# Optimization experiments

Measured on AMD Instinct MI355X. Metric: run time of the kernel, lower is better.

Reference implementation:

```python
"""One inference step (DEPTH layers) of a hybrid causal decoder trunk: HGRN2 gated linear
recurrence (state expansion) in parallel with a chunked causal gMLP spatial-gating mixer,
merged by per-channel sigmoid gates, followed by a gated ConvFFN; sandwich RMSNorm on every sub-layer.

Inputs:
  x_prompt       (BATCH, SEQ, D_MODEL)       new sequences, positions 0..SEQ-1
  x_sample       (DEC_BATCH, DEC_SEQ, D_MODEL) new tokens at positions PAST_LEN..PAST_LEN+DEC_SEQ-1
  state_hgrn     (DEPTH, DEC_BATCH, H_A, DK_A, DV_A)   HGRN2 recurrent matrix state after PAST_LEN tokens
  cache_ffn_conv (DEPTH, DEC_BATCH, CONV_W-1, 2*D_FF)  last CONV_W-1 up-projected FFN rows
  weights (stacked over DEPTH; lb_param has DEPTH+1 rows)
Output tuple:
  (y_prompt          (BATCH, SEQ, D_MODEL),
   y_sample          (DEC_BATCH, DEC_SEQ, D_MODEL),
   new_state_hgrn_prompt (DEPTH, BATCH, H_A, DK_A, DV_A),
   new_state_hgrn_sample (DEPTH, DEC_BATCH, H_A, DK_A, DV_A),
   new_conv_prompt   (DEPTH, BATCH, CONV_W-1, 2*D_FF),
   new_conv_sample   (DEPTH, DEC_BATCH, CONV_W-1, 2*D_FF),
   new_gmlp_v_sample (DEPTH, DEC_BATCH, DEC_SEQ, D_B))   normalised v rows of the chunk opened at PAST_LEN
"""
import jax, jax.numpy as jnp
from jax import lax
import numpy as np

D_MODEL = 1024
BATCH = 8
SEQ = 2048
DEPTH = 1
DEC_BATCH = 128
DEC_SEQ = 4

H_A = 8
DK_A = 128
DV_A = 64
D_QA = H_A * DK_A
D_VA = H_A * DV_A
HGRN_CHUNK = 64
H_B = 4
CH_B = 128
D_B = H_B * CH_B
CHUNK = 128
D_FF = 2816
CONV_W = 3
EPS = 1e-6

SIZES = (D_QA, D_QA, D_VA, D_VA, D_B, D_B, D_MODEL, D_MODEL)
D_IN = sum(SIZES)
SPLIT_IDX = tuple(int(s) for s in np.cumsum(SIZES)[:-1])


def rms_norm(x, g):
    xf = x.astype(jnp.float32)
    y = xf * lax.rsqrt(jnp.mean(xf * xf, axis=-1, keepdims=True) + EPS)
    return (y * g.astype(jnp.float32)).astype(x.dtype)


def layer_norm(x, g, b):
    xf = x.astype(jnp.float32)
    mu = jnp.mean(xf, axis=-1, keepdims=True)
    xc = xf - mu
    y = xc * lax.rsqrt(jnp.mean(xc * xc, axis=-1, keepdims=True) + EPS)
    return (y * g.astype(jnp.float32) + b.astype(jnp.float32)).astype(x.dtype)


def hgrn2_chunk(S, q, k, i, logf):
    C = q.shape[-2]
    b = jnp.cumsum(logf, axis=-2)
    causal = jnp.tril(jnp.ones((C, C), dtype=bool))
    diff = b[..., :, None, :] - b[..., None, :, :]
    decay = jnp.exp(jnp.where(causal[:, :, None], diff, -jnp.inf))
    scores = jnp.einsum('bhtk,bhtsk,bhsk->bhts', q, decay, k)
    o = jnp.einsum('bhts,bhsv->bhtv', scores, i) + jnp.einsum('bhtk,bhkv->bhtv', q * jnp.exp(b), S)
    b_last = b[..., -1:, :]
    S_new = jnp.exp(b_last[..., 0, :])[..., None] * S + jnp.einsum('bhsk,bhsv->bhkv', k * jnp.exp(b_last - b), i)
    return S_new, o


def hgrn2_mixer(q, f_logit, i, S0, lb):
    B, L, _ = q.shape
    qf = jax.nn.silu(q.astype(jnp.float32))
    f = lb + (1.0 - lb) * jax.nn.sigmoid(f_logit.astype(jnp.float32))
    logf = jnp.log(f)
    k = 1.0 - f
    heads = lambda t, d: t.reshape(B, L, H_A, d).transpose(0, 2, 1, 3)
    qh, kh, lfh = heads(qf, DK_A), heads(k, DK_A), heads(logf, DK_A)
    ih = heads(i.astype(jnp.float32), DV_A)
    C = HGRN_CHUNK if L % HGRN_CHUNK == 0 else L
    nc = L // C
    to_chunks = lambda t: jnp.moveaxis(t.reshape(B, H_A, nc, C, t.shape[-1]), 2, 0)
    S_fin, o = lax.scan(lambda S, xs: hgrn2_chunk(S, *xs), S0.astype(jnp.float32),
                        (to_chunks(qh), to_chunks(kh), to_chunks(ih), to_chunks(lfh)))
    o = jnp.moveaxis(o, 0, 2).reshape(B, H_A, L, DV_A).transpose(0, 2, 1, 3)
    return o, S_fin


def chunk_spatial_gate(u, vn, w_s, b_s):
    B, L, _ = u.shape
    c = min(L, CHUNK)
    n = L // c
    vg = vn.reshape(B, n, c, H_B, CH_B)
    w = jnp.tril(w_s[:, :c, :c])
    s = jnp.einsum('gts,bnsgc->bntgc', w, vg) + b_s[:, :c].T[None, None, :, :, None]
    return u * s.reshape(B, L, D_B)


def decoder_layer(x, S0, conv_prev, lb, mix_pre_g, w_in, hgrn_norm_g, gmlp_ln_g, gmlp_ln_b, w_s, b_s,
                  w_pa, w_pb, w_o, mix_post_g, ffn_pre_g, w_up, conv_w, conv_b, w_down, ffn_post_g):
    B, L, _ = x.shape
    xn = rms_norm(x, mix_pre_g)
    z = xn @ w_in
    q, f_logit, i, og, u, v, ga, gb = jnp.split(z, SPLIT_IDX, axis=-1)
    oa, S_new = hgrn2_mixer(q, f_logit, i, S0, lb)
    oa = rms_norm(oa.astype(x.dtype), hgrn_norm_g) * jax.nn.silu(og.reshape(B, L, H_A, DV_A))
    oa = oa.reshape(B, L, D_VA)
    vn = layer_norm(jax.nn.gelu(v), gmlp_ln_g, gmlp_ln_b)
    ob = chunk_spatial_gate(jax.nn.gelu(u), vn, w_s, b_s)
    h = jax.nn.sigmoid(ga) * (oa @ w_pa) + jax.nn.sigmoid(gb) * (ob @ w_pb)
    x = x + rms_norm(h @ w_o, mix_post_g)
    xn = rms_norm(x, ffn_pre_g)
    up = xn @ w_up
    hp = jnp.concatenate([conv_prev.astype(up.dtype), up], axis=1)
    conv = conv_b + sum(conv_w[j] * hp[:, j:j + L] for j in range(CONV_W))
    gate, val = jnp.split(conv, 2, axis=-1)
    x = x + rms_norm((jax.nn.gelu(gate) * val) @ w_down, ffn_post_g)
    return x, S_new, hp[:, -(CONV_W - 1):], vn


def setup_inputs(seed: int = 0) -> dict:
    key = jax.random.key(seed)
    ks = jax.random.split(key, 24)
    nrm = lambda k, shape, s: jax.random.normal(k, shape, jnp.float32) * s
    gain = lambda k, shape: 1.0 + 0.05 * jax.random.normal(k, shape, jnp.float32)
    return {
        'x_prompt': nrm(ks[0], (BATCH, SEQ, D_MODEL), 1.0),
        'x_sample': nrm(ks[1], (DEC_BATCH, DEC_SEQ, D_MODEL), 1.0),
        'state_hgrn': nrm(ks[2], (DEPTH, DEC_BATCH, H_A, DK_A, DV_A), 0.5),
        'cache_ffn_conv': nrm(ks[3], (DEPTH, DEC_BATCH, CONV_W - 1, 2 * D_FF), 1.0),
        'lb_param': nrm(ks[4], (DEPTH + 1, D_QA), 0.1),
        'mix_pre_g': gain(ks[5], (DEPTH, D_MODEL)),
        'w_in': nrm(ks[6], (DEPTH, D_MODEL, D_IN), D_MODEL ** -0.5),
        'hgrn_norm_g': gain(ks[7], (DEPTH, DV_A)),
        'gmlp_ln_g': gain(ks[8], (DEPTH, D_B)),
        'gmlp_ln_b': nrm(ks[9], (DEPTH, D_B), 0.02),
        'w_s': nrm(ks[10], (DEPTH, H_B, CHUNK, CHUNK), CHUNK ** -0.5),
        'b_s': 1.0 + nrm(ks[11], (DEPTH, H_B, CHUNK), 0.1),
        'w_pa': nrm(ks[12], (DEPTH, D_VA, D_MODEL), D_VA ** -0.5),
        'w_pb': nrm(ks[13], (DEPTH, D_B, D_MODEL), D_B ** -0.5),
        'w_o': nrm(ks[14], (DEPTH, D_MODEL, D_MODEL), D_MODEL ** -0.5),
        'mix_post_g': gain(ks[15], (DEPTH, D_MODEL)),
        'ffn_pre_g': gain(ks[16], (DEPTH, D_MODEL)),
        'w_up': nrm(ks[17], (DEPTH, D_MODEL, 2 * D_FF), D_MODEL ** -0.5),
        'conv_w': nrm(ks[18], (DEPTH, CONV_W, 2 * D_FF), CONV_W ** -0.5),
        'conv_b': nrm(ks[19], (DEPTH, 2 * D_FF), 0.02),
        'w_down': nrm(ks[20], (DEPTH, D_FF, D_MODEL), D_FF ** -0.5),
        'ffn_post_g': gain(ks[21], (DEPTH, D_MODEL)),
    }


def reference(x_prompt, x_sample, state_hgrn, cache_ffn_conv, lb_param, mix_pre_g, w_in, hgrn_norm_g,
              gmlp_ln_g, gmlp_ln_b, w_s, b_s, w_pa, w_pb, w_o, mix_post_g, ffn_pre_g, w_up, conv_w,
              conv_b, w_down, ffn_post_g):
    lb_all = jnp.cumsum(jax.nn.softmax(lb_param.astype(jnp.float32), axis=0), axis=0)
    yp, ys = x_prompt, x_sample
    sp_l, ss_l, cp_l, cs_l, vs_l = [], [], [], [], []
    S_zero = jnp.zeros((x_prompt.shape[0], H_A, DK_A, DV_A), jnp.float32)
    conv_zero = jnp.zeros((x_prompt.shape[0], CONV_W - 1, 2 * D_FF), x_prompt.dtype)
    for l in range(DEPTH):
        w = (mix_pre_g[l], w_in[l], hgrn_norm_g[l], gmlp_ln_g[l], gmlp_ln_b[l], w_s[l], b_s[l],
             w_pa[l], w_pb[l], w_o[l], mix_post_g[l], ffn_pre_g[l], w_up[l], conv_w[l], conv_b[l],
             w_down[l], ffn_post_g[l])
        yp, sp, cp, _ = decoder_layer(yp, S_zero, conv_zero, lb_all[l], *w)
        ys, ss, cs, vs = decoder_layer(ys, state_hgrn[l], cache_ffn_conv[l], lb_all[l], *w)
        sp_l.append(sp); ss_l.append(ss); cp_l.append(cp); cs_l.append(cs); vs_l.append(vs)
    return (yp, ys, jnp.stack(sp_l), jnp.stack(ss_l), jnp.stack(cp_l), jnp.stack(cs_l), jnp.stack(vs_l))
```

## Files before the change

kernel.hip:

```cpp
#include <hip/hip_runtime.h>
#include <cstdio>
#include <cstdint>
namespace pg8 {
#define PG8_LAS __attribute__((address_space(3)))
typedef unsigned short bf16_t;
typedef short bf16x8 __attribute__((ext_vector_type(8)));
typedef float f32x4 __attribute__((ext_vector_type(4)));
typedef unsigned u32x4 __attribute__((ext_vector_type(4)));
constexpr int BM = 256, BK = 64, HALF = 128, HTB = HALF * BK * 2  , STAGE_BYTES = 8 * HTB, NXCD = 8, WGM = 8;

__host__ __device__ __forceinline__ int lds_byte(int r, int c) { const int st = (r >> 4) * 2 + (c >> 5), rr = r & 15, cc = c & 31, ob = rr * 64 + cc * 2; return st * 1024 + (ob ^ (((ob >> 9) & 1) << 5)); }
__host__ __device__ __forceinline__ void stage_rc(int b, int& R, int& C) { const int st = b / 1024, sb = b % 1024, swz = sb ^ (((sb >> 9) & 1) << 5); R = (st >> 1) * 16 + swz / 64; C = (st & 1) * 32 + (swz % 64) / 2; }
__host__ __device__ __forceinline__ int perm32(int rho) { const int n = rho >> 4, i = rho & 15; return 8 * (i >> 2) + 4 * n + (i & 3); }

struct Unit { int pm, pn; };
struct Gemm { const bf16_t* A; const bf16_t* Bt; int M, N, K, lda; };

struct StaticOrder {
    int nM, nN, nwg, G, c;
    __host__ __device__ void init(int M, int N, int G_, int c_) { nM = M / BM; nN = N / BM; nwg = nM * nN; G = G_; c = c_; }
    __host__ __device__ bool next(int i, Unit& u) const {
        const long L = (long)i * G + c; if (L >= nwg) return false;
        int wgid = (int)L; { const int q = nwg / NXCD, r = nwg % NXCD, xcd = wgid % NXCD, off = wgid / NXCD; wgid = (xcd < r ? xcd * (q + 1) : r * (q + 1) + (xcd - r) * q) + off; }
        const int nig = WGM * nN, gid = wgid / nig, fm = gid * WGM, gsz = (nM - fm) < WGM ? (nM - fm) : WGM;
        u.pm = fm + ((wgid % nig) % gsz); u.pn = (wgid % nig) / gsz; return true;
    }
    __device__ __forceinline__ void a_ready(const Unit&) const {}
    __device__ __forceinline__ void done(const Unit&) const {}
};

typedef __bf16 bf16x2_t __attribute__((ext_vector_type(2)));
typedef float f32x2_t __attribute__((ext_vector_type(2)));
__device__ __forceinline__ unsigned cvt_pk_bf16(float lo, float hi) { const f32x2_t v = {lo, hi}; const bf16x2_t b = __builtin_convertvector(v, bf16x2_t); return __builtin_bit_cast(unsigned, b); }
typedef float f32x2 __attribute__((ext_vector_type(2)));
__device__ __forceinline__ f32x2 gelu_pk(f32x2 v) {
    const f32x2 av = __builtin_elementwise_abs(v), d = av * 0.2316418882f + 1.0f;
    f32x2 t; t.x = __builtin_amdgcn_rcpf(d.x); t.y = __builtin_amdgcn_rcpf(d.y);
    f32x2 q = t * 0.5307027145f + (-0.7265760135f); q = q * t + 0.7107068705f; q = q * t + (-0.142248368f); q = q * t + 0.127414796f; q = q * t;
    const f32x2 s = (v * v) * (-0.72134752044f);
    f32x2 e; e.x = __builtin_amdgcn_exp2f(s.x); e.y = __builtin_amdgcn_exp2f(s.y);
    const f32x2 m = v * (q * e), r = v - m;
    f32x2 o; o.x = v.x < 0.f ? m.x : r.x; o.y = v.y < 0.f ? m.y : r.y; return o;
}

template <int ACT  > struct EpiBf16 {
    static constexpr bool PERM = true, AFTER_DRAIN = false; static_assert(ACT == 0 || ACT == 1, "EpiBf16: ACT is 0 (none) or 1 (gelu_pk)");
    bf16_t* O; int ldc; const float* bias; int split_cols; size_t split_stride; float scale0;
    __device__ __forceinline__ void operator()(const f32x4 (&acc)[2][2][4][2], const Unit& u, int wr, int wc, int fr, int fq) const {
        const int row0 = u.pm * BM + wr * 64 + fr; int colt = u.pn * BM; bf16_t* base = O;
        float sc = 1.f; if (split_cols) { const int t = colt / split_cols; base += (size_t)t * split_stride; colt -= t * split_cols; if (t == 0) sc = scale0; }
        const int col0 = colt + wc * 32 + 8 * fq, bcol0 = u.pn * BM + wc * 32 + 8 * fq;
        f32x4 bv[2][2];
#pragma unroll
        for (int bj = 0; bj < 2; ++bj)
#pragma unroll
            for (int n = 0; n < 2; ++n) bv[bj][n] = bias ? *(const f32x4*)(bias + bcol0 + bj * HALF + 4 * n) : (f32x4){0.f, 0.f, 0.f, 0.f};
#pragma unroll
        for (int ai = 0; ai < 2; ++ai)
#pragma unroll
            for (int m = 0; m < 4; ++m) { bf16_t* rowp = base + (size_t)(row0 + ai * HALF + m * 16) * ldc + col0;
#pragma unroll
                for (int bj = 0; bj < 2; ++bj) { f32x4 v0 = acc[ai][bj][m][0] + bv[bj][0], v1 = acc[ai][bj][m][1] + bv[bj][1];
                    if (ACT == 1) { f32x2 a = gelu_pk((f32x2){v0[0], v0[1]}), b = gelu_pk((f32x2){v0[2], v0[3]}), c = gelu_pk((f32x2){v1[0], v1[1]}), d = gelu_pk((f32x2){v1[2], v1[3]});
                        v0 = (f32x4){a.x, a.y, b.x, b.y}; v1 = (f32x4){c.x, c.y, d.x, d.y}; }
                    v0 = v0 * sc; v1 = v1 * sc; u32x4 w; w.x = cvt_pk_bf16(v0[0], v0[1]); w.y = cvt_pk_bf16(v0[2], v0[3]); w.z = cvt_pk_bf16(v1[0], v1[1]); w.w = cvt_pk_bf16(v1[2], v1[3]);
                    *(u32x4*)(rowp + bj * HALF) = w; } }
    }
};

template <class Epi, class Sched, bool ALIGN_EPI = false, bool SP2 = false>
__device__ __forceinline__ void gemm_phase(PG8_LAS unsigned char* lds, const Gemm g, const Sched& S, const Epi& E) {
    const int tid = threadIdx.x, wid = __builtin_amdgcn_readfirstlane(tid >> 6), lane = tid & 63, wr = wid >> 2, wc = wid & 3, fr = lane & 15, fq = lane >> 4;
    const int K = g.K, nt = K / BK;
    unsigned voffA[2], voffB[2];
#pragma unroll
    for (int i = 0; i < 2; ++i) { int R, C; stage_rc(tid * 16 + i * 8192, R, C); const int Rb = Epi::PERM ? ((R & ~31) + perm32(R & 31)) : R;
        voffA[i] = (unsigned)(R * g.lda + C) * 2u; voffB[i] = (unsigned)(Rb * K + C) * 2u; }
    const size_t kstep = (size_t)(BK * 2);
    const size_t hstepA = (size_t)HALF * g.lda * 2, hstepB = (size_t)HALF * K * 2;
    const size_t tstepA = 2 * hstepA, tstepB = 2 * hstepB;
    const unsigned ldsw = (unsigned)wid * 1024u;
    const int aoff = lds_byte(wr * 64 + fr, fq * 8), boff = lds_byte(wc * 32 + fr, fq * 8);
#define PG8_SA(b, h) (((b) * 2 + (h)) * HTB)
#define PG8_SB(b, h) ((4 + (b) * 2 + (h)) * HTB)
#define PG8_STAGE(bufoff, gbase, voff) do { _Pragma("unroll") for (int _i = 0; _i < 2; ++_i) \
        __builtin_amdgcn_global_load_lds((const unsigned*)((const char*)(gbase) + (voff)[_i]), (PG8_LAS unsigned*)(lds + (bufoff) + ldsw + _i * 8192), 16, 0, 0); } while (0)
#define PG8_LDA(dst, b, h) do { _Pragma("unroll") for (int m = 0; m < 4; ++m) _Pragma("unroll") for (int k = 0; k < 2; ++k) dst[m][k] = *(const PG8_LAS bf16x8*)(lds + PG8_SA(b, h) + aoff + m * 2048 + k * 1024); } while (0)
#define PG8_LDB(dst, b, h) do { _Pragma("unroll") for (int n = 0; n < 2; ++n) _Pragma("unroll") for (int k = 0; k < 2; ++k) dst[n][k] = *(const PG8_LAS bf16x8*)(lds + PG8_SB(b, h) + boff + n * 2048 + k * 1024); } while (0)
#define PG8_MMA(ai, bj, At, Bt) do { __builtin_amdgcn_s_setprio(1); _Pragma("unroll") for (int m = 0; m < 4; ++m) _Pragma("unroll") for (int n = 0; n < 2; ++n) _Pragma("unroll") for (int k = 0; k < 2; ++k) \
        acc[ai][bj][m][n] = __builtin_amdgcn_mfma_f32_16x16x32_bf16(Bt[n][k], At[m][k], acc[ai][bj][m][n], 0, 0, 0); __builtin_amdgcn_s_setprio(0); } while (0)
#define PG8_WAIT_V(n) asm volatile("s_waitcnt vmcnt(" #n ")" ::: "memory")
#define PG8_WAIT_L(n) asm volatile("s_waitcnt lgkmcnt(" #n ")" ::: "memory")
#define PG8_BAR __builtin_amdgcn_s_barrier()
#define PG8_SCHED __builtin_amdgcn_sched_barrier(0)
    Unit cur, nxt; int ui = 0;
    if (!S.next(0, cur)) return;
    f32x4 acc[2][2][4][2];
#pragma unroll
    for (int a = 0; a < 2; ++a)
#pragma unroll
        for (int b = 0; b < 2; ++b)
#pragma unroll
            for (int m = 0; m < 4; ++m)
#pragma unroll
                for (int n = 0; n < 2; ++n) acc[a][b][m][n] = (f32x4){0.f, 0.f, 0.f, 0.f};
    bf16x8 At[4][2], B0[2][2], B1[2][2];
    const char* cA = (const char*)g.A + (size_t)cur.pm * tstepA; const char* cB = (const char*)g.Bt + (size_t)cur.pn * tstepB;
    S.a_ready(cur);
    if constexpr (SP2) {
        PG8_STAGE(PG8_SB(0, 0), cB, voffB); PG8_STAGE(PG8_SB(0, 1), cB + hstepB, voffB); PG8_STAGE(PG8_SA(0, 0), cA, voffA); PG8_STAGE(PG8_SA(0, 1), cA + hstepA, voffA);
        if (wr == 1) PG8_BAR;
        PG8_WAIT_V(2); PG8_BAR;
        PG8_STAGE(PG8_SB(1, 0), cB + kstep, voffB); PG8_STAGE(PG8_SA(1, 0), cA + kstep, voffA); PG8_STAGE(PG8_SB(1, 1), cB + hstepB + kstep, voffB);
        PG8_WAIT_V(6); PG8_BAR;
    } else {
        PG8_STAGE(PG8_SB(0, 0), cB, voffB); PG8_STAGE(PG8_SA(0, 0), cA, voffA); PG8_STAGE(PG8_SB(0, 1), cB + hstepB, voffB); PG8_STAGE(PG8_SA(0, 1), cA + hstepA, voffA);
        if (wr == 1) PG8_BAR;
        PG8_WAIT_V(4); PG8_BAR;
        PG8_STAGE(PG8_SB(1, 0), cB + kstep, voffB); PG8_STAGE(PG8_SA(1, 0), cA + kstep, voffA); PG8_STAGE(PG8_SB(1, 1), cB + hstepB + kstep, voffB);
        PG8_WAIT_V(6); PG8_BAR;
    }
    for (;;) {
        const bool has_next = S.next(ui + 1, nxt);
        const char* nA = has_next ? (const char*)g.A + (size_t)nxt.pm * tstepA : cA; const char* nB = has_next ? (const char*)g.Bt + (size_t)nxt.pn * tstepB : cB;
        for (int t = 0; t < nt; t += 2) {
            const bool last = (t == nt - 2);
            const char* a1 = cA + (size_t)(t + 1) * kstep;
            const char* a2 = last ? nA : cA + (size_t)(t + 2) * kstep; const char* b2 = last ? nB : cB + (size_t)(t + 2) * kstep;
            const char* a3 = a2 + kstep; const char* b3 = b2 + kstep;
            if (last && has_next) S.a_ready(nxt);
            if constexpr (SP2) {
            PG8_LDB(B0, 0, 0); PG8_LDB(B1, 0, 1); PG8_SCHED; PG8_LDA(At, 0, 0); PG8_STAGE(PG8_SA(1, 1), a1 + hstepA, voffA);
            PG8_WAIT_V(8); PG8_WAIT_L(0); PG8_BAR; PG8_MMA(0, 0, At, B0); PG8_MMA(0, 1, At, B1); PG8_BAR; PG8_SCHED;
            PG8_LDA(At, 0, 1); PG8_STAGE(PG8_SB(0, 0), b2, voffB); PG8_STAGE(PG8_SB(0, 1), b2 + hstepB, voffB); PG8_STAGE(PG8_SA(0, 0), a2, voffA);
            PG8_WAIT_V(8); PG8_WAIT_L(0); PG8_BAR; PG8_MMA(1, 0, At, B0); PG8_MMA(1, 1, At, B1); PG8_BAR; PG8_SCHED;
            PG8_LDB(B0, 1, 0); PG8_LDB(B1, 1, 1); PG8_SCHED; PG8_LDA(At, 1, 0); PG8_STAGE(PG8_SA(0, 1), a2 + hstepA, voffA);
            PG8_WAIT_V(8); PG8_WAIT_L(0); PG8_BAR; PG8_MMA(0, 0, At, B0); PG8_MMA(0, 1, At, B1); PG8_BAR; PG8_SCHED;
            PG8_LDA(At, 1, 1); PG8_STAGE(PG8_SB(1, 0), b3, voffB); PG8_STAGE(PG8_SB(1, 1), b3 + hstepB, voffB); PG8_STAGE(PG8_SA(1, 0), a3, voffA);
            PG8_WAIT_V(8); PG8_WAIT_L(0); PG8_BAR; PG8_MMA(1, 0, At, B0); PG8_MMA(1, 1, At, B1); PG8_BAR; PG8_SCHED;
            } else {
            PG8_LDB(B0, 0, 0); PG8_SCHED; PG8_LDA(At, 0, 0); PG8_STAGE(PG8_SA(1, 1), a1 + hstepA, voffA);
            PG8_WAIT_L(8); PG8_BAR; PG8_WAIT_L(0); PG8_MMA(0, 0, At, B0); PG8_BAR; PG8_SCHED;
            PG8_LDB(B1, 0, 1); PG8_STAGE(PG8_SB(0, 0), b2, voffB);
            PG8_BAR; PG8_WAIT_L(0); PG8_MMA(0, 1, At, B1); PG8_BAR;
            PG8_LDA(At, 0, 1); PG8_STAGE(PG8_SA(0, 0), a2, voffA);
            PG8_BAR; PG8_WAIT_L(0); PG8_MMA(1, 0, At, B0); PG8_BAR; PG8_SCHED;
            PG8_STAGE(PG8_SB(0, 1), b2 + hstepB, voffB);
            PG8_WAIT_V(6); PG8_BAR; PG8_MMA(1, 1, At, B1); PG8_BAR;
            PG8_LDB(B0, 1, 0); PG8_SCHED; PG8_LDA(At, 1, 0); PG8_STAGE(PG8_SA(0, 1), a2 + hstepA, voffA);
            PG8_WAIT_L(8); PG8_BAR; PG8_WAIT_L(0); PG8_MMA(0, 0, At, B0); PG8_BAR; PG8_SCHED;
            PG8_LDB(B1, 1, 1); PG8_STAGE(PG8_SB(1, 0), b3, voffB);
            PG8_BAR; PG8_WAIT_L(0); PG8_MMA(0, 1, At, B1); PG8_BAR;
            PG8_LDA(At, 1, 1); PG8_STAGE(PG8_SA(1, 0), a3, voffA);
            PG8_BAR; PG8_WAIT_L(0); PG8_MMA(1, 0, At, B0); PG8_BAR; PG8_SCHED;
            PG8_STAGE(PG8_SB(1, 1), b3 + hstepB, voffB);
            PG8_WAIT_V(6); PG8_BAR; PG8_MMA(1, 1, At, B1); PG8_BAR;
            }
// ... 125 lines not shown
    float* C; const bf16_t* Z; int gcol;
    __device__ __forceinline__ void operator()(const f32x4 (&acc)[2][2][4][2], const Unit& u, int wr, int wc, int fr, int fq) const {
        const int row0 = u.pm * BM + wr * 64 + fr, col0 = u.pn * BM + wc * 32 + 8 * fq;
#pragma unroll
        for (int ai = 0; ai < 2; ++ai)
#pragma unroll
            for (int m = 0; m < 4; ++m) { const size_t r = (size_t)(row0 + ai * HALF + m * 16);
#pragma unroll
                for (int bj = 0; bj < 2; ++bj) { const u32x4 gw = *(const u32x4*)(Z + r * 6144 + gcol + col0 + bj * HALF);
                    const f32x4 a = acc[ai][bj][m][0], b = acc[ai][bj][m][1];
                    f32x4 o0, o1; o0[0] = a[0] * bf_lo(gw.x); o0[1] = a[1] * bf_hi(gw.x); o0[2] = a[2] * bf_lo(gw.y); o0[3] = a[3] * bf_hi(gw.y);
                    o1[0] = b[0] * bf_lo(gw.z); o1[1] = b[1] * bf_hi(gw.z); o1[2] = b[2] * bf_lo(gw.w); o1[3] = b[3] * bf_hi(gw.w);
                    float* p = C + r * 1024 + col0 + bj * HALF; *(f32x4*)p = o0; *(f32x4*)(p + 4) = o1; } }
    }
};
struct EpiComb {
    static constexpr bool PERM = true, AFTER_DRAIN = false;
    bf16_t* H; const float* Hf; const bf16_t* Z; int gcol;
    __device__ __forceinline__ void operator()(const f32x4 (&acc)[2][2][4][2], const Unit& u, int wr, int wc, int fr, int fq) const {
        const int row0 = u.pm * BM + wr * 64 + fr, col0 = u.pn * BM + wc * 32 + 8 * fq;
#pragma unroll
        for (int ai = 0; ai < 2; ++ai)
#pragma unroll
            for (int m = 0; m < 4; ++m) { const size_t r = (size_t)(row0 + ai * HALF + m * 16);
#pragma unroll
                for (int bj = 0; bj < 2; ++bj) { const u32x4 gw = *(const u32x4*)(Z + r * 6144 + gcol + col0 + bj * HALF);
                    const float* hp = Hf + r * 1024 + col0 + bj * HALF; const f32x4 h0 = *(const f32x4*)hp, h1 = *(const f32x4*)(hp + 4);
                    const f32x4 a = acc[ai][bj][m][0], b = acc[ai][bj][m][1];
                    u32x4 w; w.x = cvt_pk_bf16(h0[0] + a[0] * bf_lo(gw.x), h0[1] + a[1] * bf_hi(gw.x)); w.y = cvt_pk_bf16(h0[2] + a[2] * bf_lo(gw.y), h0[3] + a[3] * bf_hi(gw.y));
                    w.z = cvt_pk_bf16(h1[0] + b[0] * bf_lo(gw.z), h1[1] + b[1] * bf_hi(gw.z)); w.w = cvt_pk_bf16(h1[2] + b[2] * bf_lo(gw.w), h1[3] + b[3] * bf_hi(gw.w));
                    *(u32x4*)(H + r * 1024 + col0 + bj * HALF) = w; } }
    }
};
}
constexpr int NWAVES = 8, NT = 512;
constexpr int MP = 16384, MS = 512, M = MP + MS;
constexpr int D = 1024, DIN = 6144, FF = 2816, FF2 = 5632;
constexpr int ZQ = 0, ZF = 1024, ZI = 2048, ZOG = 2560, ZU = 3072, ZV = 3584, ZGA = 4096, ZGB = 5120;
constexpr float EPS = 1e-6f;
constexpr size_t O_YP = 0, O_YS = 16777216, O_SP = 17301504, O_SS = 17825792, O_CP = 26214400, O_CS = 26304512, O_VS = 27746304, O_END = 28008448;
constexpr size_t MiB = 1u << 20, KiB = 1u << 10;
constexpr size_t WS_CTL = 0, CTL_ZERO_BYTES = 1 * MiB;
constexpr size_t WS_WIN = 1 * MiB, WS_WPA = 13 * MiB, WS_WPB = 14 * MiB, WS_WO = 15 * MiB, WS_WUP = 17 * MiB, WS_WDN = 28 * MiB;
constexpr size_t WS_LB = 33 * MiB + 512 * KiB;
constexpr size_t WS_WSB = 33 * MiB + 576 * KiB;
constexpr size_t WS_XN = 34 * MiB;
constexpr size_t WS_Z = 67 * MiB;
constexpr size_t WS_OA = 265 * MiB, WS_OB = 281 * MiB + 512 * KiB;
constexpr size_t WS_HF = 298 * MiB;
constexpr size_t WS_H = 364 * MiB;
constexpr size_t WS_Y = 67 * MiB;
constexpr size_t WS_UP = 133 * MiB;
constexpr size_t WS_G = 314 * MiB + 512 * KiB;
constexpr size_t WS_END = 406 * MiB;
constexpr int CW_BAR = 4096;

constexpr int RING_OFF = 0, RING_BYTES = 131072;
constexpr int LDSCTL_OFF = RING_BYTES, MISC_OFF = LDSCTL_OFF + 320;
constexpr int AUX_OFF = RING_BYTES + 1024;
constexpr int LDS_BYTES = 147456;

#define GAS __attribute__((address_space(1)))
#define LAS __attribute__((address_space(3)))
typedef unsigned short bf16;
typedef unsigned v4u __attribute__((ext_vector_type(4)));
typedef unsigned v2u __attribute__((ext_vector_type(2)));
typedef float f32x4 __attribute__((ext_vector_type(4)));
#define LDS_WAIT() asm volatile("s_waitcnt lgkmcnt(0)" ::: "memory")
__device__ __forceinline__ unsigned f2bf(float f) { unsigned u = __builtin_bit_cast(unsigned, f); return (u + 0x7fffu + ((u >> 16) & 1u)) >> 16; }
__device__ __forceinline__ unsigned pk2(float lo, float hi) { return f2bf(lo) | (f2bf(hi) << 16); }
__device__ __forceinline__ float bf2f(unsigned short h) { return __uint_as_float(((unsigned)h) << 16); }
__device__ __forceinline__ float bflo(unsigned w) { return __uint_as_float(w << 16); }
__device__ __forceinline__ float bfhi(unsigned w) { return __uint_as_float(w & 0xffff0000u); }
__device__ __forceinline__ float wave_sum(float v) {
#pragma unroll
    for (int o = 1; o < 64; o <<= 1) v += __shfl_xor(v, o);
    return v;
}

#define XB_TMO      128
#define XB_XCNT(j)  (256  + 64 * (j))
#define XB_XSUB(j)  (1280 + 64 * (j))
#define XB_XGEN(j)  (2304 + 64 * (j))
#define XB_TOP      3328
#define XB_TOPGEN   3392
#define XCD_BAR_WORDS 3456
#define XB_SPIN_CAP (1u << 18)
// ... 17 lines not shown
        for (unsigned j = 0; j < 16; ++j) { const unsigned c = xb_ld(&bar[XB_XCNT(j)]); sum += c; cnt += (c > 0u) ? 1u : 0u; mine = (j == x) ? c : mine; }
        if (sum == G) break;
        __builtin_amdgcn_s_sleep(1);
        if ((++sp & 255u) == 0u) { if (xb_ld(&bar[XB_TMO])) break; if (sp > XB_SPIN_CAP) { atomicAdd(&bar[XB_TMO], 1u); break; } }
    }
    nloc = mine > 0u ? mine : 1u; nx = cnt > 0u ? cnt : 1u;
}
__device__ __forceinline__ void xcd_barrier(const XcdBarrier& b) {
    asm volatile("s_waitcnt vmcnt(0)" ::: "memory");
    __syncthreads();
    if (threadIdx.x == 0) {
        unsigned* bar = b.bar;
        __builtin_amdgcn_s_waitcnt(0);
        unsigned nloc = b.st[0], nx = b.st[1];
        if (nloc == 0u) { xcd_barrier_complete(bar, b.x, nloc, nx); b.st[0] = nloc; b.st[1] = nx; }
        const unsigned old = xb_add(&bar[XB_XSUB(b.x)], 1u);
        const unsigned gen = old / nloc;
        if (old + 1u == (gen + 1u) * nloc) {
            __builtin_amdgcn_fence(__ATOMIC_RELEASE, "agent");
            asm volatile("s_waitcnt vmcnt(0)" ::: "memory");
            const unsigned og = xb_add(&bar[XB_TOP], 1u);
            const unsigned tg = og / nx;
            if (og + 1u == (tg + 1u) * nx) xb_add(&bar[XB_TOPGEN], 1u);
            else XB_SPIN(xb_ld(&bar[XB_TOPGEN]) == tg, bar);
            __builtin_amdgcn_fence(__ATOMIC_ACQUIRE, "agent");
            xb_add(&bar[XB_XGEN(b.x)], 1u);
            asm volatile("s_waitcnt vmcnt(0)" ::: "memory");
        } else {
            XB_SPIN(xb_ld(&bar[XB_XGEN(b.x)]) == gen, bar);
            __builtin_amdgcn_fence(__ATOMIC_ACQUIRE, "agent");
            asm volatile("s_waitcnt vmcnt(0)" ::: "memory");
        }
    }
    __syncthreads();
}

__device__ __forceinline__ void p0_transpose_item(const float* W, int N, bf16* WT, int ldwt, int koff, LAS float* scr, int item, int lane) {
    const int nblk = N / 32, kb = item / nblk, nb = item % nblk, k0 = 64 * kb, n0 = 32 * nb;
#pragma unroll 8
    for (int i = 0; i < 32; ++i) { const int kk = 2 * i + (lane >> 5); scr[kk * 33 + (lane & 31)] = W[(size_t)(k0 + kk) * N + n0 + (lane & 31)]; }
    LDS_WAIT(); asm volatile("" ::: "memory");
    const int c = lane & 7;
#pragma unroll
    for (int j = 0; j < 4; ++j) { const int n = (lane >> 3) + 8 * j; const LAS float* s = scr + (8 * c) * 33 + n;
        v4u o; o.x = pk2(s[0 * 33], s[1 * 33]); o.y = pk2(s[2 * 33], s[3 * 33]); o.z = pk2(s[4 * 33], s[5 * 33]); o.w = pk2(s[6 * 33], s[7 * 33]);
        *(GAS v4u*)(WT + (size_t)(n0 + n) * ldwt + koff + k0 + 8 * c) = o; }
    LDS_WAIT(); asm volatile("" ::: "memory");
}
__device__ __forceinline__ void rms_row_to_bf16(const float* xrow, const float* g, bf16* orow, int lane) {
    const GAS f32x4* xr = (const GAS f32x4*)xrow + lane; const GAS f32x4* gr = (const GAS f32x4*)g + lane;
    f32x4 v[4]; float s = 0.f;
#pragma unroll
    for (int j = 0; j < 4; ++j) { v[j] = xr[64 * j]; s += (v[j].x * v[j].x + v[j].y * v[j].y) + (v[j].z * v[j].z + v[j].w * v[j].w); }
    const float r = 1.0f / sqrtf(wave_sum(s) * (1.f / D) + EPS);
    GAS v2u* o8 = (GAS v2u*)orow + lane;
#pragma unroll
    for (int j = 0; j < 4; ++j) { const f32x4 gg = gr[64 * j]; v2u o; o.x = pk2(v[j].x * r * gg.x, v[j].y * r * gg.y); o.y = pk2(v[j].z * r * gg.z, v[j].w * r * gg.w); o8[64 * j] = o; }
}
constexpr int HG_TB = 16;
__device__ __forceinline__ void hgrn_recurrent(LAS unsigned char* lds, const bf16* Z, int row0, int T, int h, const float* S0, float* Sout, bf16* OA, const float* ng, int tid) {
    LAS float* Lq = (LAS float*)lds;
    LAS float* Lf = Lq + HG_TB * 128;
    LAS float* Li = Lf + HG_TB * 128;
    LAS float* Lo = Li + HG_TB * 64;
    const int lane = tid & 63, kg = tid >> 6;
    float S[16];
// ... 355 lines not shown
        const bf16x8v bW = *(const LAS bf16x8v*)(lds + GM_W + (16 * w + c) * GM_P + (32 * ks + 8 * g4) * 2);
#pragma unroll
        for (int ct = 0; ct < 8; ++ct) { const bf16x8v aV = hc_tr8(lds + GM_VN + (32 * ks + 8 * g4 + q) * GM_P + (16 * ct + 4 * p) * 2, 4 * GM_P);
            acc[ct] = __builtin_amdgcn_mfma_f32_16x16x32_bf16(aV, bW, acc[ct], 0, 0, 0); } }
#pragma unroll
    for (int ct = 0; ct < 8; ++ct) { v2u o; o.x = pg8::cvt_pk_bf16(bflo(gu[ct].x) * (acc[ct][0] + bsv), bfhi(gu[ct].x) * (acc[ct][1] + bsv)); o.y = pg8::cvt_pk_bf16(bflo(gu[ct].y) * (acc[ct][2] + bsv), bfhi(gu[ct].y) * (acc[ct][3] + bsv));
        *(GAS v2u*)(OB + orow * 512 + 128 * g + 16 * ct + 4 * g4) = o; }
    __syncthreads();
}
struct Args { const float* in[22]; float* out; unsigned char* ws; };
__global__ void __launch_bounds__(NWAVES * 64, 2) mk_fwd(Args args) {
    extern __shared__ __attribute__((aligned(16))) unsigned char lds[];
    LAS unsigned char* L = (LAS unsigned char*)lds;
    volatile LAS unsigned* MISC = (volatile LAS unsigned*)(L + MISC_OFF);
    const int tid = threadIdx.x, lane = tid & 63, wave = __builtin_amdgcn_readfirstlane(tid >> 6);
    const int G = gridDim.x, bx = blockIdx.x;
    const int vcu = (G % 8 == 0) ? (bx % 8) * (G / 8) + bx / 8 : bx;
    unsigned char* ws = args.ws;
    for (int u = tid; u < (LDS_BYTES - LDSCTL_OFF) / 4; u += NT) ((LAS unsigned*)(L + LDSCTL_OFF))[u] = 0u;
    __syncthreads();
    XcdBarrier bar = xcd_barrier_post((unsigned*)(ws + WS_CTL) + CW_BAR, MISC + 8);

    const float* x_prompt = args.in[0]; const float* x_sample = args.in[1]; const float* state_hgrn = args.in[2]; const float* cache_conv = args.in[3];
    const float* lb_param = args.in[4]; const float* mix_pre_g = args.in[5]; const float* w_in = args.in[6]; const float* hgrn_norm_g = args.in[7];
    const float* gmlp_ln_g = args.in[8]; const float* gmlp_ln_b = args.in[9]; const float* w_s = args.in[10]; const float* b_s = args.in[11];
    const float* w_pa = args.in[12]; const float* w_pb = args.in[13]; const float* w_o = args.in[14]; const float* mix_post_g = args.in[15];
    const float* ffn_pre_g = args.in[16]; const float* w_up = args.in[17]; const float* conv_w = args.in[18]; const float* conv_b = args.in[19];
    const float* w_down = args.in[20]; const float* ffn_post_g = args.in[21];
    float* out = args.out;
    bf16* WinT = (bf16*)(ws + WS_WIN); bf16* WpaT = (bf16*)(ws + WS_WPA); bf16* WpbT = (bf16*)(ws + WS_WPB); bf16* WoT = (bf16*)(ws + WS_WO);
    bf16* WupT = (bf16*)(ws + WS_WUP); bf16* WdnT = (bf16*)(ws + WS_WDN); float* LB = (float*)(ws + WS_LB); bf16* WSB = (bf16*)(ws + WS_WSB);
    bf16* XN = (bf16*)(ws + WS_XN); bf16* Z = (bf16*)(ws + WS_Z); bf16* OA = (bf16*)(ws + WS_OA); bf16* OB = (bf16*)(ws + WS_OB);
    float* HF = (float*)(ws + WS_HF); bf16* H = (bf16*)(ws + WS_H); float* Y = (float*)(ws + WS_Y); bf16* UP = (bf16*)(ws + WS_UP); bf16* GG = (bf16*)(ws + WS_G);
    bf16* ZX = (bf16*)out;
    float* X1 = out;

    {
        LAS float* scr = (LAS float*)(L + RING_OFF + wave * 16384);
        const int gw = vcu * NWAVES + wave, NGW = G * NWAVES;
        constexpr int I_IN = (D / 64) * (DIN / 32), I_PA = (512 / 64) * (D / 32), I_O = (D / 64) * (D / 32), I_UP = (D / 64) * (FF2 / 32), I_DN = (FF / 64) * (D / 32);
        constexpr int NITEMS = I_IN + 2 * I_PA + I_O + I_UP + I_DN;
        for (int it = gw; it < NITEMS; it += NGW) {
            int r = it;
            if (r < I_IN) { p0_transpose_item(w_in, DIN, WinT, D, 0, scr, r, lane); continue; } r -= I_IN;
            if (r < I_PA) { p0_transpose_item(w_pa, D, WpaT, 512, 0, scr, r, lane); continue; } r -= I_PA;
            if (r < I_PA) { p0_transpose_item(w_pb, D, WpbT, 512, 0, scr, r, lane); continue; } r -= I_PA;
            if (r < I_O) { p0_transpose_item(w_o, D, WoT, D, 0, scr, r, lane); continue; } r -= I_O;
            if (r < I_UP) { p0_transpose_item(w_up, FF2, WupT, D, 0, scr, r, lane); continue; } r -= I_UP;
            p0_transpose_item(w_down, D, WdnT, FF, 0, scr, r, lane);
        }
        for (int m = gw; m < M; m += NGW) { const float* xr = (m < MP) ? x_prompt + (size_t)m * D : x_sample + (size_t)(m - MP) * D; rms_row_to_bf16(xr, mix_pre_g, XN + (size_t)m * D, lane); }
        if (bx >= 8 && bx < 24) for (int i = (bx - 8) * 4096 + tid; i < (bx - 7) * 4096; i += NT) { const int t = (i >> 7) & 127, s_ = i & 127; WSB[i] = (bf16)f2bf(s_ <= t ? w_s[i] : 0.f); }
        if (bx == 0) for (int k = tid; k < 1024; k += NT) LB[k] = 1.0f / (1.0f + __expf(lb_param[1024 + k] - lb_param[k]));
    }
    xcd_barrier(bar);

    { pg8::Gemm g{XN, WinT, M, DIN, D, D}; pg8::StaticOrder S; S.init(M, DIN, G, bx); pg8::EpiZ E{Z, LB, ZX};
      pg8::gemm_phase<pg8::EpiZ, pg8::StaticOrder, true, true>(L + RING_OFF, g, S, E); }
    xcd_barrier(bar);

    if (bx < 64) {
        const int b = bx >> 3, h = bx & 7;
        hgrn_chunked(L, Z, ZX, b, h, out + O_SP + (size_t)bx * 8192, OA, hgrn_norm_g, tid);
    } else {
        { const int wi = (bx - 64) * NWAVES + wave; if (wi < 1024) { const int sb = wi >> 3, h = wi & 7;
            hgrn_sample_wave(L + wave * 4096, Z, sb, h, state_hgrn + (size_t)wi * 8192, out + O_SS + (size_t)wi * 8192, OA, hgrn_norm_g, lane); } }
        __syncthreads();
        for (int it = bx - 64; it < 512 + 128; it += G - 64) {
            if (it < 512) { const int b = it >> 6, n = (it >> 2) & 15, g = it & 3; gmlp_prompt_bng(L, Z, b * 2048 + n * 128, g, gmlp_ln_g, gmlp_ln_b, WSB, b_s, OB, tid); }
            else gmlp_sample_item(L, Z, it - 512, gmlp_ln_g, gmlp_ln_b, w_s, b_s, OB, out + O_VS, tid);
        }
    }
    xcd_barrier(bar);

    { pg8::Gemm g{OA, WpaT, M, D, 512, 512}; pg8::StaticOrder S; S.init(M, D, G, bx); pg8::EpiGateF32 E{HF, Z, ZGA};
      pg8::gemm_phase<pg8::EpiGateF32, pg8::StaticOrder, true, true>(L + RING_OFF, g, S, E); }
    xcd_barrier(bar);
    { pg8::Gemm g{OB, WpbT, M, D, 512, 512}; pg8::StaticOrder S; S.init(M, D, G, bx); pg8::EpiComb E{H, HF, Z, ZGB};
      pg8::gemm_phase<pg8::EpiComb, pg8::StaticOrder, true, true>(L + RING_OFF, g, S, E); }
    xcd_barrier(bar);
    { pg8::Gemm g{H, WoT, M, D, D, D}; pg8::StaticOrder S; S.init(M, D, G, bx); pg8::EpiF32 E{Y, D};
      pg8::gemm_phase<pg8::EpiF32, pg8::StaticOrder, true, true>(L + RING_OFF, g, S, E); }
    xcd_barrier(bar);
    {
        const int gw = bx * NWAVES + wave, NGW = G * NWAVES;
        for (int m = gw; m < M; m += NGW) {
            const float* xr = (m < MP) ? x_prompt + (size_t)m * D : x_sample + (size_t)(m - MP) * D;
            const GAS f32x4* yr = (const GAS f32x4*)(Y + (size_t)m * D) + lane; const GAS f32x4* xv = (const GAS f32x4*)xr + lane;
            f32x4 y[4]; float s = 0.f;
#pragma unroll
            for (int j = 0; j < 4; ++j) { y[j] = yr[64 * j]; s += (y[j].x * y[j].x + y[j].y * y[j].y) + (y[j].z * y[j].z + y[j].w * y[j].w); }
            const float r = 1.0f / sqrtf(wave_sum(s) * (1.f / D) + EPS); float s2 = 0.f;
            GAS f32x4* x1r = (GAS f32x4*)(X1 + (size_t)m * D) + lane;
#pragma unroll
            for (int j = 0; j < 4; ++j) { const f32x4 gg = ((const GAS f32x4*)mix_post_g)[lane + 64 * j]; const f32x4 xx = xv[64 * j];
                y[j].x = xx.x + y[j].x * r * gg.x; y[j].y = xx.y + y[j].y * r * gg.y; y[j].z = xx.z + y[j].z * r * gg.z; y[j].w = xx.w + y[j].w * r * gg.w;
                x1r[64 * j] = y[j]; s2 += (y[j].x * y[j].x + y[j].y * y[j].y) + (y[j].z * y[j].z + y[j].w * y[j].w); }
            const float r2 = 1.0f / sqrtf(wave_sum(s2) * (1.f / D) + EPS);
            GAS v2u* o8 = (GAS v2u*)(XN + (size_t)m * D) + lane;
#pragma unroll
            for (int j = 0; j < 4; ++j) { const f32x4 gg = ((const GAS f32x4*)ffn_pre_g)[lane + 64 * j]; v2u o; o.x = pk2(y[j].x * r2 * gg.x, y[j].y * r2 * gg.y); o.y = pk2(y[j].z * r2 * gg.z, y[j].w * r2 * gg.w); o8[64 * j] = o; }
        }
    }
    xcd_barrier(bar);
    { pg8::Gemm g{XN, WupT, M, FF2, D, D}; pg8::StaticOrder S; S.init(M, FF2, G, bx); pg8::EpiBf16<0> E{UP, FF2, nullptr, 0, 0, 1.f};
      pg8::gemm_phase<pg8::EpiBf16<0>, pg8::StaticOrder, true, true>(L + RING_OFF, g, S, E); }
    xcd_barrier(bar);
    for (int it = bx; it < (M / 16) * (FF / 8) / NT; it += G) { const int idx = it * NT + tid; conv_gate_item(UP, cache_conv, conv_w, conv_b, GG, out + O_CP, out + O_CS, idx / (FF / 8), idx % (FF / 8)); }
    xcd_barrier(bar);
    { pg8::Gemm g{GG, WdnT, M, D, FF, FF}; pg8::StaticOrder S; S.init(M, D, G, bx); pg8::EpiF32 E{Y, D};
      pg8::gemm_phase<pg8::EpiF32, pg8::StaticOrder, true, true>(L + RING_OFF, g, S, E); }
    xcd_barrier(bar);
    {
        const int gw = bx * NWAVES + wave, NGW = G * NWAVES;
        const bool bad = xb_ld((unsigned*)(ws + WS_CTL) + CW_BAR + XB_TMO) != 0u;
        for (int m = gw; m < M; m += NGW) {
            const GAS f32x4* yr = (const GAS f32x4*)(Y + (size_t)m * D) + lane; GAS f32x4* x1r = (GAS f32x4*)(X1 + (size_t)m * D) + lane;
            f32x4 y[4]; float s = 0.f;
#pragma unroll
            for (int j = 0; j < 4; ++j) { y[j] = yr[64 * j]; s += (y[j].x * y[j].x + y[j].y * y[j].y) + (y[j].z * y[j].z + y[j].w * y[j].w); }
            float r = 1.0f / sqrtf(wave_sum(s) * (1.f / D) + EPS); if (bad) r = __builtin_nanf("");
#pragma unroll
            for (int j = 0; j < 4; ++j) { const f32x4 gg = ((const GAS f32x4*)ffn_post_g)[lane + 64 * j]; f32x4 xx = x1r[64 * j];
                xx.x += y[j].x * r * gg.x; xx.y += y[j].y * r * gg.y; xx.z += y[j].z * r * gg.z; xx.w += y[j].w * r * gg.w; x1r[64 * j] = xx; }
        }
    }
}

extern "C" void kernel_launch(void* const* d_in, const int* in_sizes, int n_in, void* d_out, int out_size, void* d_ws, size_t ws_size, hipStream_t stream) {
    static int grid = 0;
    if (grid == 0) {
        if (n_in != 22 || (size_t)out_size != O_END || ws_size < WS_END) { fprintf(stderr, "kernel_launch: unexpected shapes (n_in %d out %d ws %zu)\n", n_in, out_size, ws_size); grid = -1; return; }
        int dev = 0, cus = 0, per_cu = 0;
        if (hipGetDevice(&dev) != hipSuccess || hipDeviceGetAttribute(&cus, hipDeviceAttributeMultiprocessorCount, dev) != hipSuccess) { grid = -1; return; }
        if (hipFuncSetAttribute((const void*)mk_fwd, hipFuncAttributeMaxDynamicSharedMemorySize, LDS_BYTES) != hipSuccess) { fprintf(stderr, "kernel_launch: hipFuncSetAttribute failed\n"); grid = -1; return; }
        if (hipOccupancyMaxActiveBlocksPerMultiprocessor(&per_cu, (const void*)mk_fwd, NWAVES * 64, LDS_BYTES) != hipSuccess || per_cu < 1) { fprintf(stderr, "kernel_launch: occupancy query says %d blocks per CU\n", per_cu); (void)hipGetLastError(); grid = -1; return; }
        grid = cus;
        if (grid != 256) { fprintf(stderr, "kernel_launch: built for 256 CUs, found %d\n", cus); grid = -1; return; }
    }
    if (grid < 0) return;
    (void)hipMemsetAsync((char*)d_ws + WS_CTL, 0, CTL_ZERO_BYTES, stream);
    Args a{};
    for (int i = 0; i < 22; ++i) a.in[i] = (const float*)d_in[i];
    a.out = (float*)d_out; a.ws = (unsigned char*)d_ws;
    hipLaunchKernelGGL(mk_fwd, dim3(grid), dim3(NWAVES * 64), LDS_BYTES, stream, a);
}
```

Baseline: 1.114 ms.

## Split-K the decode-row GEMMs into fp32 slabs and reduce in epilogues

The 512 decode (sample) rows are split out of four GEMMs (gating Pa/Pb, output projection Wo, FFN down-projection). Those rows now run as split-K work units, 8 tiles times KS slices, writing fp32 partial slabs that later row-wise passes sum. The prompt-only GEMMs run unchanged on the full grid. A per-block counter replaces a full barrier before the sample Wo GEMM, letting the prompt Wo GEMM overlap the sample gate combine. The aim is to spread the small-M decode tail across more CUs. The cost is extra slab traffic, extra workspace, and a new spin-wait synchronisation.

```diff
diff --git a/kernel.hip b/kernel.hip
--- a/kernel.hip
+++ b/kernel.hip
@@ -13,8 +13,8 @@
 __host__ __device__ __forceinline__ void stage_rc(int b, int& R, int& C) { const int st = b / 1024, sb = b % 1024, swz = sb ^ (((sb >> 9) & 1) << 5); R = (st >> 1) * 16 + swz / 64; C = (st & 1) * 32 + (swz % 64) / 2; }
 __host__ __device__ __forceinline__ int perm32(int rho) { const int n = rho >> 4, i = rho & 15; return 8 * (i >> 2) + 4 * n + (i & 3); }
 
-struct Unit { int pm, pn; };
-struct Gemm { const bf16_t* A; const bf16_t* Bt; int M, N, K, lda; };
+struct Unit { int pm, pn, ks; };
+struct Gemm { const bf16_t* A; const bf16_t* Bt; int M, N, K, lda, ldb, ksl; };
 
 struct StaticOrder {
     int nM, nN, nwg, G, c;
@@ -23,7 +23,7 @@
         const long L = (long)i * G + c; if (L >= nwg) return false;
         int wgid = (int)L; { const int q = nwg / NXCD, r = nwg % NXCD, xcd = wgid % NXCD, off = wgid / NXCD; wgid = (xcd < r ? xcd * (q + 1) : r * (q + 1) + (xcd - r) * q) + off; }
         const int nig = WGM * nN, gid = wgid / nig, fm = gid * WGM, gsz = (nM - fm) < WGM ? (nM - fm) : WGM;
-        u.pm = fm + ((wgid % nig) % gsz); u.pn = (wgid % nig) / gsz; return true;
+        u.pm = fm + ((wgid % nig) % gsz); u.pn = (wgid % nig) / gsz; u.ks = 0; return true;
     }
     __device__ __forceinline__ void a_ready(const Unit&) const {}
     __device__ __forceinline__ void done(const Unit&) const {}
@@ -75,9 +75,9 @@
     unsigned voffA[2], voffB[2];
 #pragma unroll
     for (int i = 0; i < 2; ++i) { int R, C; stage_rc(tid * 16 + i * 8192, R, C); const int Rb = Epi::PERM ? ((R & ~31) + perm32(R & 31)) : R;
-        voffA[i] = (unsigned)(R * g.lda + C) * 2u; voffB[i] = (unsigned)(Rb * K + C) * 2u; }
+        voffA[i] = (unsigned)(R * g.lda + C) * 2u; voffB[i] = (unsigned)(Rb * g.ldb + C) * 2u; }
     const size_t kstep = (size_t)(BK * 2);
-    const size_t hstepA = (size_t)HALF * g.lda * 2, hstepB = (size_t)HALF * K * 2;
+    const size_t hstepA = (size_t)HALF * g.lda * 2, hstepB = (size_t)HALF * g.ldb * 2;
     const size_t tstepA = 2 * hstepA, tstepB = 2 * hstepB;
     const unsigned ldsw = (unsigned)wid * 1024u;
     const int aoff = lds_byte(wr * 64 + fr, fq * 8), boff = lds_byte(wc * 32 + fr, fq * 8);
@@ -105,7 +105,7 @@
 #pragma unroll
                 for (int n = 0; n < 2; ++n) acc[a][b][m][n] = (f32x4){0.f, 0.f, 0.f, 0.f};
     bf16x8 At[4][2], B0[2][2], B1[2][2];
-    const char* cA = (const char*)g.A + (size_t)cur.pm * tstepA; const char* cB = (const char*)g.Bt + (size_t)cur.pn * tstepB;
+    const char* cA = (const char*)g.A + (size_t)cur.pm * tstepA + (size_t)cur.ks * g.ksl; const char* cB = (const char*)g.Bt + (size_t)cur.pn * tstepB + (size_t)cur.ks * g.ksl;
     S.a_ready(cur);
     if constexpr (SP2) {
         PG8_STAGE(PG8_SB(0, 0), cB, voffB); PG8_STAGE(PG8_SB(0, 1), cB + hstepB, voffB); PG8_STAGE(PG8_SA(0, 0), cA, voffA); PG8_STAGE(PG8_SA(0, 1), cA + hstepA, voffA);
@@ -122,7 +122,7 @@
     }
     for (;;) {
         const bool has_next = S.next(ui + 1, nxt);
-        const char* nA = has_next ? (const char*)g.A + (size_t)nxt.pm * tstepA : cA; const char* nB = has_next ? (const char*)g.Bt + (size_t)nxt.pn * tstepB : cB;
+        const char* nA = has_next ? (const char*)g.A + (size_t)nxt.pm * tstepA + (size_t)nxt.ks * g.ksl : cA; const char* nB = has_next ? (const char*)g.Bt + (size_t)nxt.pn * tstepB + (size_t)nxt.ks * g.ksl : cB;
         for (int t = 0; t < nt; t += 2) {
             const bool last = (t == nt - 2);
             const char* a1 = cA + (size_t)(t + 1) * kstep;
@@ -314,6 +314,28 @@
                     *(u32x4*)(H + r * 1024 + col0 + bj * HALF) = w; } }
     }
 };
+
+struct SampleSplitOrder {
+    int KS, c;
+    __device__ __forceinline__ bool next(int i, Unit& u) const { if (i > 0 || c >= 8 * KS) return false; u.ks = c % KS; const int t = c / KS; u.pn = t & 3; u.pm = 64 + (t >> 2); return true; }
+    __device__ __forceinline__ void a_ready(const Unit&) const {}
+    __device__ __forceinline__ void done(const Unit&) const {}
+};
+struct EpiSlabF32 {
+    static constexpr bool PERM = false, AFTER_DRAIN = false;
+    float* S;
+    __device__ __forceinline__ void operator()(const f32x4 (&acc)[2][2][4][2], const Unit& u, int wr, int wc, int fr, int fq) const {
+        const int row0 = (u.pm - 64) * BM + wr * 64 + fr, col0 = u.pn * BM + wc * 32 + 4 * fq; float* base = S + (size_t)u.ks * 512 * 1024;
+#pragma unroll
+        for (int ai = 0; ai < 2; ++ai)
+#pragma unroll
+            for (int m = 0; m < 4; ++m) { float* rowp = base + (size_t)(row0 + ai * HALF + m * 16) * 1024 + col0;
+#pragma unroll
+                for (int bj = 0; bj < 2; ++bj)
+#pragma unroll
+                    for (int n = 0; n < 2; ++n) *(f32x4*)(rowp + bj * HALF + n * 16) = acc[ai][bj][m][n]; }
+    }
+};
 }
 constexpr int NWAVES = 8, NT = 512;
 constexpr int MP = 16384, MS = 512, M = MP + MS;
@@ -334,7 +356,11 @@
 constexpr size_t WS_Y = 67 * MiB;
 constexpr size_t WS_UP = 133 * MiB;
 constexpr size_t WS_G = 314 * MiB + 512 * KiB;
-constexpr size_t WS_END = 406 * MiB;
+constexpr size_t WS_SLAB8 = 34 * MiB;
+constexpr size_t WS_SLAB4 = 406 * MiB;
+constexpr size_t WS_SLABA = 414 * MiB, WS_SLABB = 418 * MiB;
+constexpr size_t WS_END = 422 * MiB;
+constexpr int CW_CNT = 8192;
 constexpr int CW_BAR = 4096;
 
 constexpr int RING_OFF = 0, RING_BYTES = 131072;
@@ -418,6 +444,17 @@
             asm volatile("s_waitcnt vmcnt(0)" ::: "memory");
         }
     }
+    __syncthreads();
+}
+
+__device__ __forceinline__ void publish_count(unsigned* cnt) {
+    asm volatile("s_waitcnt vmcnt(0)" ::: "memory"); __syncthreads();
+    if (threadIdx.x == 0) { __builtin_amdgcn_fence(__ATOMIC_RELEASE, "agent"); asm volatile("s_waitcnt vmcnt(0)" ::: "memory"); (void)xb_add(cnt, 1u); }
+}
+__device__ __forceinline__ void wait_count(unsigned* cnt, unsigned need, unsigned* tmo) {
+    if (threadIdx.x < 64) { unsigned sp = 0;
+        while ((unsigned)__builtin_amdgcn_readfirstlane(xb_ld(cnt)) < need) { __builtin_amdgcn_s_sleep(2); if (++sp > (1u << 20)) { if (threadIdx.x == 0) atomicAdd(tmo, 1u); break; } }
+        __builtin_amdgcn_fence(__ATOMIC_ACQUIRE, "agent"); asm volatile("s_waitcnt vmcnt(0)" ::: "memory"); }
     __syncthreads();
 }
 
@@ -839,7 +876,9 @@
     bf16* WupT = (bf16*)(ws + WS_WUP); bf16* WdnT = (bf16*)(ws + WS_WDN); float* LB = (float*)(ws + WS_LB); bf16* WSB = (bf16*)(ws + WS_WSB);
     bf16* XN = (bf16*)(ws + WS_XN); bf16* Z = (bf16*)(ws + WS_Z); bf16* OA = (bf16*)(ws + WS_OA); bf16* OB = (bf16*)(ws + WS_OB);
     float* HF = (float*)(ws + WS_HF); bf16* H = (bf16*)(ws + WS_H); float* Y = (float*)(ws + WS_Y); bf16* UP = (bf16*)(ws + WS_UP); bf16* GG = (bf16*)(ws + WS_G);
+    float* SLAB8 = (float*)(ws + WS_SLAB8); float* SLAB4 = (float*)(ws + WS_SLAB4); float* SLABA = (float*)(ws + WS_SLABA); float* SLABB = (float*)(ws + WS_SLABB);
     bf16* ZX = (bf16*)out;
+    int KSUB = 256; asm volatile("" : "+s"(KSUB));
     float* X1 = out;
 
     {
@@ -862,7 +901,7 @@
     }
     xcd_barrier(bar);
 
-    { pg8::Gemm g{XN, WinT, M, DIN, D, D}; pg8::StaticOrder S; S.init(M, DIN, G, bx); pg8::EpiZ E{Z, LB, ZX};
+    { pg8::Gemm g{XN, WinT, M, DIN, D, D, D, 0}; pg8::StaticOrder S; S.init(M, DIN, G, bx); pg8::EpiZ E{Z, LB, ZX};
       pg8::gemm_phase<pg8::EpiZ, pg8::StaticOrder, true, true>(L + RING_OFF, g, S, E); }
     xcd_barrier(bar);
 
@@ -880,14 +919,30 @@
     }
     xcd_barrier(bar);
 
-    { pg8::Gemm g{OA, WpaT, M, D, 512, 512}; pg8::StaticOrder S; S.init(M, D, G, bx); pg8::EpiGateF32 E{HF, Z, ZGA};
-      pg8::gemm_phase<pg8::EpiGateF32, pg8::StaticOrder, true, true>(L + RING_OFF, g, S, E); }
+    { pg8::Gemm g{OA, WpaT, MP, D, 512, 512, 512, 0}; pg8::StaticOrder S; S.init(MP, D, G, bx); pg8::EpiGateF32 E{HF, Z, ZGA};
+      pg8::gemm_phase<pg8::EpiGateF32, pg8::StaticOrder, false, true>(L + RING_OFF, g, S, E); }
+    { pg8::Gemm g{OA, WpaT, M, D, KSUB, 512, 512, 512}; pg8::SampleSplitOrder S{2, bx}; pg8::EpiSlabF32 E{SLABA};
+      pg8::gemm_phase<pg8::EpiSlabF32, pg8::SampleSplitOrder, false, true>(L + RING_OFF, g, S, E); }
     xcd_barrier(bar);
-    { pg8::Gemm g{OB, WpbT, M, D, 512, 512}; pg8::StaticOrder S; S.init(M, D, G, bx); pg8::EpiComb E{H, HF, Z, ZGB};
-      pg8::gemm_phase<pg8::EpiComb, pg8::StaticOrder, true, true>(L + RING_OFF, g, S, E); }
+    { pg8::Gemm g{OB, WpbT, MP, D, 512, 512, 512, 0}; pg8::StaticOrder S; S.init(MP, D, G, bx); pg8::EpiComb E{H, HF, Z, ZGB};
+      pg8::gemm_phase<pg8::EpiComb, pg8::StaticOrder, false, true>(L + RING_OFF, g, S, E); }
+    { pg8::Gemm g{OB, WpbT, M, D, KSUB, 512, 512, 512}; pg8::SampleSplitOrder S{2, bx}; pg8::EpiSlabF32 E{SLABB};
+      pg8::gemm_phase<pg8::EpiSlabF32, pg8::SampleSplitOrder, false, true>(L + RING_OFF, g, S, E); }
     xcd_barrier(bar);
-    { pg8::Gemm g{H, WoT, M, D, D, D}; pg8::StaticOrder S; S.init(M, D, G, bx); pg8::EpiF32 E{Y, D};
-      pg8::gemm_phase<pg8::EpiF32, pg8::StaticOrder, true, true>(L + RING_OFF, g, S, E); }
+    {
+        for (int r = bx * 2 + (wave >> 2); r < bx * 2 + 2; r += 2) { const int cidx = (wave & 3) * 256 + lane * 4; const size_t o = (size_t)r * 1024 + cidx;
+            const f32x4 a0 = *(const GAS f32x4*)(SLABA + o), a1 = *(const GAS f32x4*)(SLABA + 512 * 1024 + o), b0 = *(const GAS f32x4*)(SLABB + o), b1 = *(const GAS f32x4*)(SLABB + 512 * 1024 + o);
+            const v2u ga = *(const GAS v2u*)(Z + (size_t)(MP + r) * DIN + ZGA + cidx), gb = *(const GAS v2u*)(Z + (size_t)(MP + r) * DIN + ZGB + cidx);
+            v2u hw; hw.x = pk2(bflo(ga.x) * (a0[0] + a1[0]) + bflo(gb.x) * (b0[0] + b1[0]), bfhi(ga.x) * (a0[1] + a1[1]) + bfhi(gb.x) * (b0[1] + b1[1]));
+            hw.y = pk2(bflo(ga.y) * (a0[2] + a1[2]) + bflo(gb.y) * (b0[2] + b1[2]), bfhi(ga.y) * (a0[3] + a1[3]) + bfhi(gb.y) * (b0[3] + b1[3]));
+            *(GAS v2u*)(H + (size_t)(MP + r) * D + cidx) = hw; }
+        publish_count((unsigned*)(ws + WS_CTL) + CW_CNT);
+    }
+    { pg8::Gemm g{H, WoT, MP, D, D, D, D, 0}; pg8::StaticOrder S; S.init(MP, D, G, bx); pg8::EpiF32 E{Y, D};
+      pg8::gemm_phase<pg8::EpiF32, pg8::StaticOrder, false, true>(L + RING_OFF, g, S, E); }
+    wait_count((unsigned*)(ws + WS_CTL) + CW_CNT, (unsigned)G, (unsigned*)(ws + WS_CTL) + CW_BAR + XB_TMO);
+    { pg8::Gemm g{H, WoT, M, D, KSUB, D, D, 512}; pg8::SampleSplitOrder S{4, bx}; pg8::EpiSlabF32 E{SLAB4};
+      pg8::gemm_phase<pg8::EpiSlabF32, pg8::SampleSplitOrder, false, true>(L + RING_OFF, g, S, E); }
     xcd_barrier(bar);
     {
         const int gw = bx * NWAVES + wave, NGW = G * NWAVES;
@@ -896,7 +951,8 @@
             const GAS f32x4* yr = (const GAS f32x4*)(Y + (size_t)m * D) + lane; const GAS f32x4* xv = (const GAS f32x4*)xr + lane;
             f32x4 y[4]; float s = 0.f;
 #pragma unroll
-            for (int j = 0; j < 4; ++j) { y[j] = yr[64 * j]; s += (y[j].x * y[j].x + y[j].y * y[j].y) + (y[j].z * y[j].z + y[j].w * y[j].w); }
+            for (int j = 0; j < 4; ++j) { if (m < MP) y[j] = yr[64 * j]; else { const GAS f32x4* sp = (const GAS f32x4*)(SLAB4 + (size_t)(m - MP) * D) + lane + 64 * j; y[j] = (sp[0] + sp[512 * 256]) + (sp[2 * 512 * 256] + sp[3 * 512 * 256]); }
+                s += (y[j].x * y[j].x + y[j].y * y[j].y) + (y[j].z * y[j].z + y[j].w * y[j].w); }
             const float r = 1.0f / sqrtf(wave_sum(s) * (1.f / D) + EPS); float s2 = 0.f;
             GAS f32x4* x1r = (GAS f32x4*)(X1 + (size_t)m * D) + lane;
 #pragma unroll
@@ -910,13 +966,15 @@
         }
     }
     xcd_barrier(bar);
-    { pg8::Gemm g{XN, WupT, M, FF2, D, D}; pg8::StaticOrder S; S.init(M, FF2, G, bx); pg8::EpiBf16<0> E{UP, FF2, nullptr, 0, 0, 1.f};
+    { pg8::Gemm g{XN, WupT, M, FF2, D, D, D, 0}; pg8::StaticOrder S; S.init(M, FF2, G, bx); pg8::EpiBf16<0> E{UP, FF2, nullptr, 0, 0, 1.f};
       pg8::gemm_phase<pg8::EpiBf16<0>, pg8::StaticOrder, true, true>(L + RING_OFF, g, S, E); }
     xcd_barrier(bar);
     for (int it = bx; it < (M / 16) * (FF / 8) / NT; it += G) { const int idx = it * NT + tid; conv_gate_item(UP, cache_conv, conv_w, conv_b, GG, out + O_CP, out + O_CS, idx / (FF / 8), idx % (FF / 8)); }
     xcd_barrier(bar);
-    { pg8::Gemm g{GG, WdnT, M, D, FF, FF}; pg8::StaticOrder S; S.init(M, D, G, bx); pg8::EpiF32 E{Y, D};
-      pg8::gemm_phase<pg8::EpiF32, pg8::StaticOrder, true, true>(L + RING_OFF, g, S, E); }
+    { pg8::Gemm g{GG, WdnT, MP, D, FF, FF, FF, 0}; pg8::StaticOrder S; S.init(MP, D, G, bx); pg8::EpiF32 E{Y, D};
+      pg8::gemm_phase<pg8::EpiF32, pg8::StaticOrder, false, true>(L + RING_OFF, g, S, E); }
+    { pg8::Gemm g{GG, WdnT, M, D, KSUB, FF, FF, 512}; pg8::SampleSplitOrder S{11, bx}; pg8::EpiSlabF32 E{SLAB8};
+      pg8::gemm_phase<pg8::EpiSlabF32, pg8::SampleSplitOrder, false, true>(L + RING_OFF, g, S, E); }
     xcd_barrier(bar);
     {
         const int gw = bx * NWAVES + wave, NGW = G * NWAVES;
@@ -925,7 +983,10 @@
             const GAS f32x4* yr = (const GAS f32x4*)(Y + (size_t)m * D) + lane; GAS f32x4* x1r = (GAS f32x4*)(X1 + (size_t)m * D) + lane;
             f32x4 y[4]; float s = 0.f;
 #pragma unroll
-            for (int j = 0; j < 4; ++j) { y[j] = yr[64 * j]; s += (y[j].x * y[j].x + y[j].y * y[j].y) + (y[j].z * y[j].z + y[j].w * y[j].w); }
+            for (int j = 0; j < 4; ++j) { if (m < MP) y[j] = yr[64 * j]; else { const GAS f32x4* sp = (const GAS f32x4*)(SLAB8 + (size_t)(m - MP) * D) + lane + 64 * j; f32x4 a = sp[0];
+#pragma unroll
+                    for (int ks = 1; ks < 11; ++ks) a = a + sp[(size_t)ks * 512 * 256]; y[j] = a; }
+                s += (y[j].x * y[j].x + y[j].y * y[j].y) + (y[j].z * y[j].z + y[j].w * y[j].w); }
             float r = 1.0f / sqrtf(wave_sum(s) * (1.f / D) + EPS); if (bad) r = __builtin_nanf("");
 #pragma unroll
             for (int j = 0; j < 4; ++j) { const f32x4 gg = ((const GAS f32x4*)ffn_post_g)[lane + 64 * j]; f32x4 xx = x1r[64 * j];
```

Result: no change. 1.098 ms (-1.4%).
